# Performance work log

Measured on AMD Instinct MI355X. Metric: run time of the kernel, lower is better.

## Reference

```python
"""Hybrid decoder layer: macaron SwiGLU half-step FFN -> parallel head groups
(sliding-window GQA with attention sinks | Conformer convolution module) sharing one
combined input projection and one output projection -> second macaron half-step FFN.
Post-normalisation with DeepNorm residual scaling: x <- LayerNorm(alpha*x + sublayer(x)).

Inputs : x (BATCH, SEQ, D_MODEL) float32 plus per-layer parameters stacked on a leading DEPTH axis.
Output : (BATCH, SEQ, D_MODEL) float32.
"""
import math
import jax, jax.numpy as jnp
from jax import lax

D_MODEL = 2048
BATCH = 4
SEQ = 2048
DEPTH = 1

HEAD_DIM = 64
N_Q_HEADS = 16
N_KV_HEADS = 2
GQA_GROUP = N_Q_HEADS // N_KV_HEADS
ATTN_WIDTH = N_Q_HEADS * HEAD_DIM
KV_WIDTH = N_KV_HEADS * HEAD_DIM
WINDOW = 128
BLOCK = 128
MIX_WIDTH = D_MODEL
CONV_WIDTH = MIX_WIDTH - ATTN_WIDTH
CONV_KERNEL = 31
IN_WIDTH = ATTN_WIDTH + 2 * KV_WIDTH + 2 * CONV_WIDTH
D_FF = 5632
LN_EPS = 1e-5
DEEPNORM_ALPHA = (2.0 * DEPTH) ** 0.25
DEEPNORM_BETA = (8.0 * DEPTH) ** -0.25
ATTN_SCALE = 1.0 / math.sqrt(HEAD_DIM)


def layer_norm(x, g, b):
    xf = x.astype(jnp.float32)
    mu = jnp.mean(xf, axis=-1, keepdims=True)
    var = jnp.mean(jnp.square(xf - mu), axis=-1, keepdims=True)
    y = (xf - mu) * lax.rsqrt(var + LN_EPS) * g.astype(jnp.float32) + b.astype(jnp.float32)
    return y.astype(x.dtype)


def swiglu_ffn(x, w_gate, w_up, w_down):
    h = jax.nn.silu(x @ w_gate) * (x @ w_up)
    return h @ w_down


def sliding_window_attention_with_sinks(q, k, v, sinks):
    """Causal sliding-window GQA (NoPE) with a learned per-head sink logit in the softmax
    denominator, computed over banded 128-query blocks.
    q: (B,S,Hq,Dh); k,v: (B,S,Hkv,Dh); sinks: (Hq,). Returns (B,S,Hq*Dh)."""
    B, S = q.shape[0], q.shape[1]
    nb = S // BLOCK
    qb = q.reshape(B, nb, BLOCK, N_KV_HEADS, GQA_GROUP, HEAD_DIM)
    pad = ((0, 0), (BLOCK, 0), (0, 0), (0, 0))
    kp = jnp.pad(k, pad).reshape(B, nb + 1, BLOCK, N_KV_HEADS, HEAD_DIM)
    vp = jnp.pad(v, pad).reshape(B, nb + 1, BLOCK, N_KV_HEADS, HEAD_DIM)
    kb = jnp.concatenate([kp[:, :-1], kp[:, 1:]], axis=2)
    vb = jnp.concatenate([vp[:, :-1], vp[:, 1:]], axis=2)
    scores = jnp.einsum('bnqhgd,bnkhd->bnhgqk', qb, kb).astype(jnp.float32) * ATTN_SCALE
    q_rel = jnp.arange(BLOCK)[:, None] + BLOCK
    k_rel = jnp.arange(2 * BLOCK)[None, :]
    delta = q_rel - k_rel
    band = (delta >= 0) & (delta < WINDOW)
    k_abs = jnp.arange(nb)[:, None] * BLOCK - BLOCK + k_rel
    valid = band[None] & (k_abs >= 0)[:, None, :]
    scores = jnp.where(valid[None, :, None, None], scores, jnp.finfo(jnp.float32).min)
    sink = sinks.astype(jnp.float32).reshape(N_KV_HEADS, GQA_GROUP)[None, None, :, :, None, None]
    sink = jnp.broadcast_to(sink, scores.shape[:-1] + (1,))
    probs = jax.nn.softmax(jnp.concatenate([scores, sink], axis=-1), axis=-1)[..., :-1]
    out = jnp.einsum('bnhgqk,bnkhd->bnqhgd', probs.astype(v.dtype), vb)
    return out.reshape(B, S, ATTN_WIDTH)


def conformer_conv_group(u, dw_w, dw_b, ln_g, ln_b):
    """Conformer convolution module on its head group: GLU -> causal depthwise conv (31)
    -> LayerNorm over channels -> swish. The final pointwise projection is the conv
    group's rows of the shared output projection. u: (B,S,2*CONV_WIDTH)."""
    a, gate = jnp.split(u, 2, axis=-1)
    h = a * jax.nn.sigmoid(gate)
    h = lax.conv_general_dilated(
        h, dw_w[:, None, :], window_strides=(1,), padding=[(CONV_KERNEL - 1, 0)],
        dimension_numbers=('NWC', 'WIO', 'NWC'), feature_group_count=CONV_WIDTH) + dw_b
    h = layer_norm(h, ln_g, ln_b)
    return jax.nn.silu(h)


def setup_inputs(seed: int = 0) -> dict:
    key = jax.random.key(seed)
    ks = jax.random.split(key, 24)
    L = DEPTH
    nrm = lambda k, shape, s: jax.random.normal(k, shape, jnp.float32) * s
    gain = lambda k, n: 1.0 + nrm(k, (L, n), 0.02)
    return {
        "x": nrm(ks[0], (BATCH, SEQ, D_MODEL), 1.0),
        "ffn1_w_gate": nrm(ks[1], (L, D_MODEL, D_FF), D_MODEL ** -0.5),
        "ffn1_w_up": nrm(ks[2], (L, D_MODEL, D_FF), D_MODEL ** -0.5),
        "ffn1_w_down": nrm(ks[3], (L, D_FF, D_MODEL), D_FF ** -0.5 * DEEPNORM_BETA),
        "ln1_g": gain(ks[4], D_MODEL),
        "ln1_b": nrm(ks[5], (L, D_MODEL), 0.02),
        "w_in": nrm(ks[6], (L, D_MODEL, IN_WIDTH), D_MODEL ** -0.5),
        "b_in": nrm(ks[7], (L, IN_WIDTH), 0.02),
        "attn_sinks": nrm(ks[8], (L, N_Q_HEADS), 0.5),
        "conv_dw_w": nrm(ks[9], (L, CONV_KERNEL, CONV_WIDTH), CONV_KERNEL ** -0.5),
        "conv_dw_b": nrm(ks[10], (L, CONV_WIDTH), 0.02),
        "conv_ln_g": gain(ks[11], CONV_WIDTH),
        "conv_ln_b": nrm(ks[12], (L, CONV_WIDTH), 0.02),
        "w_out": nrm(ks[13], (L, MIX_WIDTH, D_MODEL), MIX_WIDTH ** -0.5 * DEEPNORM_BETA),
        "b_out": nrm(ks[14], (L, D_MODEL), 0.02),
        "ln2_g": gain(ks[15], D_MODEL),
        "ln2_b": nrm(ks[16], (L, D_MODEL), 0.02),
        "ffn2_w_gate": nrm(ks[17], (L, D_MODEL, D_FF), D_MODEL ** -0.5),
        "ffn2_w_up": nrm(ks[18], (L, D_MODEL, D_FF), D_MODEL ** -0.5),
        "ffn2_w_down": nrm(ks[19], (L, D_FF, D_MODEL), D_FF ** -0.5 * DEEPNORM_BETA),
        "ln3_g": gain(ks[20], D_MODEL),
        "ln3_b": nrm(ks[21], (L, D_MODEL), 0.02),
    }


def reference(x, ffn1_w_gate, ffn1_w_up, ffn1_w_down, ln1_g, ln1_b, w_in, b_in, attn_sinks,
              conv_dw_w, conv_dw_b, conv_ln_g, conv_ln_b, w_out, b_out, ln2_g, ln2_b,
              ffn2_w_gate, ffn2_w_up, ffn2_w_down, ln3_g, ln3_b):
    B, S = x.shape[0], x.shape[1]
    split_points = [ATTN_WIDTH, ATTN_WIDTH + KV_WIDTH, ATTN_WIDTH + 2 * KV_WIDTH]
    for l in range(DEPTH):
        x = layer_norm(DEEPNORM_ALPHA * x + 0.5 * swiglu_ffn(x, ffn1_w_gate[l], ffn1_w_up[l], ffn1_w_down[l]),
                       ln1_g[l], ln1_b[l])
        u = x @ w_in[l] + b_in[l]
        q, k, v, conv_in = jnp.split(u, split_points, axis=-1)
        q = q.reshape(B, S, N_Q_HEADS, HEAD_DIM)
        k = k.reshape(B, S, N_KV_HEADS, HEAD_DIM)
        v = v.reshape(B, S, N_KV_HEADS, HEAD_DIM)
        attn_out = sliding_window_attention_with_sinks(q, k, v, attn_sinks[l])
        conv_out = conformer_conv_group(conv_in, conv_dw_w[l], conv_dw_b[l],
                                        conv_ln_g[l], conv_ln_b[l])
        mixed = jnp.concatenate([attn_out, conv_out], axis=-1) @ w_out[l] + b_out[l]
        x = layer_norm(DEEPNORM_ALPHA * x + mixed, ln2_g[l], ln2_b[l])
        x = layer_norm(DEEPNORM_ALPHA * x + 0.5 * swiglu_ffn(x, ffn2_w_gate[l], ffn2_w_up[l], ffn2_w_down[l]),
                       ln3_g[l], ln3_b[l])
    return x
```

## Files before the change

kernel.hip:

```cpp
#include <hip/hip_runtime.h>
#include <hip/hip_cooperative_groups.h>
#include <cstdio>
#include <cstdint>
namespace cg = cooperative_groups;
namespace pg8 {
#define PG8_LAS __attribute__((address_space(3)))
typedef unsigned short bf16_t;
typedef short bf16x8 __attribute__((ext_vector_type(8)));
typedef float f32x4 __attribute__((ext_vector_type(4)));
typedef unsigned u32x4 __attribute__((ext_vector_type(4)));
constexpr int BM = 256, BK = 64, HALF = 128, HTB = HALF * BK * 2  , STAGE_BYTES = 8 * HTB, NXCD = 8, WGM = 8;

__host__ __device__ __forceinline__ int lds_byte(int r, int c) { const int st = (r >> 4) * 2 + (c >> 5), rr = r & 15, cc = c & 31, ob = rr * 64 + cc * 2; return st * 1024 + (ob ^ (((ob >> 9) & 1) << 5)); }
__host__ __device__ __forceinline__ void stage_rc(int b, int& R, int& C) { const int st = b / 1024, sb = b % 1024, swz = sb ^ (((sb >> 9) & 1) << 5); R = (st >> 1) * 16 + swz / 64; C = (st & 1) * 32 + (swz % 64) / 2; }
__host__ __device__ __forceinline__ int perm32(int rho) { const int n = rho >> 4, i = rho & 15; return 8 * (i >> 2) + 4 * n + (i & 3); }

struct Unit { int pm, pn; };
struct Gemm { const bf16_t* A; const bf16_t* Bt; int M, N, K; };

struct StaticOrder {
    int nM, nN, nwg, G, c;
    __host__ __device__ void init(int M, int N, int G_, int c_) { nM = M / BM; nN = N / BM; nwg = nM * nN; G = G_; c = c_; }
    __host__ __device__ bool next(int i, Unit& u) const {
        const long L = (long)i * G + c; if (L >= nwg) return false;
        int wgid = (int)L; { const int q = nwg / NXCD, r = nwg % NXCD, xcd = wgid % NXCD, off = wgid / NXCD; wgid = (xcd < r ? xcd * (q + 1) : r * (q + 1) + (xcd - r) * q) + off; }
        const int nig = WGM * nN, gid = wgid / nig, fm = gid * WGM, gsz = (nM - fm) < WGM ? (nM - fm) : WGM;
        u.pm = fm + ((wgid % nig) % gsz); u.pn = (wgid % nig) / gsz; return true;
    }
    __device__ __forceinline__ void a_ready(const Unit&) const {}
    __device__ __forceinline__ void done(const Unit&) const {}
};

__device__ __forceinline__ unsigned cvt_pk_bf16(float lo, float hi) { unsigned r; asm volatile("v_cvt_pk_bf16_f32 %0, %1, %2" : "=v"(r) : "v"(lo), "v"(hi)); return r; }
typedef float f32x2 __attribute__((ext_vector_type(2)));
__device__ __forceinline__ float fast_sigmoid(float x) { return __builtin_amdgcn_rcpf(1.0f + __builtin_amdgcn_exp2f(-1.44269504089f * x)); }
struct EpiSwiGLU {
    static constexpr bool PERM = true, AFTER_DRAIN = false;
    bf16_t* O; int ldc;
    __device__ __forceinline__ void operator()(const f32x4 (&acc)[2][2][4][2], const Unit& u, int wr, int wc, int fr, int fq) const {
        const int row0 = u.pm * BM + wr * 64 + fr, col0 = u.pn * HALF + wc * 32 + 8 * fq;
#pragma unroll
        for (int ai = 0; ai < 2; ++ai)
#pragma unroll
            for (int m = 0; m < 4; ++m) {
                float h[8];
#pragma unroll
                for (int n = 0; n < 2; ++n)
#pragma unroll
                    for (int j = 0; j < 4; ++j) { const float g = acc[ai][0][m][n][j], up = acc[ai][1][m][n][j]; h[4 * n + j] = g * fast_sigmoid(g) * up; }
                u32x4 w; w.x = cvt_pk_bf16(h[0], h[1]); w.y = cvt_pk_bf16(h[2], h[3]); w.z = cvt_pk_bf16(h[4], h[5]); w.w = cvt_pk_bf16(h[6], h[7]);
                *(u32x4*)(O + (size_t)(row0 + ai * HALF + m * 16) * ldc + col0) = w; }
    }
};
struct EpiResid {
    static constexpr bool PERM = false, AFTER_DRAIN = false;
    const float* res; float* out; int ldc; const float* bias; float alpha, s;
    __device__ __forceinline__ void operator()(const f32x4 (&acc)[2][2][4][2], const Unit& u, int wr, int wc, int fr, int fq) const {
        const int row0 = u.pm * BM + wr * 64 + fr, col0 = u.pn * BM + wc * 32 + 4 * fq;
        f32x4 bv[2][2];
#pragma unroll
        for (int bj = 0; bj < 2; ++bj)
#pragma unroll
            for (int n = 0; n < 2; ++n) bv[bj][n] = bias ? *(const f32x4*)(bias + col0 + bj * HALF + n * 16) : (f32x4){0.f, 0.f, 0.f, 0.f};
#pragma unroll
        for (int ai = 0; ai < 2; ++ai)
#pragma unroll
            for (int m = 0; m < 4; ++m) { const size_t off = (size_t)(row0 + ai * HALF + m * 16) * ldc + col0;
#pragma unroll
                for (int bj = 0; bj < 2; ++bj)
#pragma unroll
                    for (int n = 0; n < 2; ++n) { const f32x4 r = *(const f32x4*)(res + off + bj * HALF + n * 16);
                        *(f32x4*)(out + off + bj * HALF + n * 16) = r * alpha + (acc[ai][bj][m][n] + bv[bj][n]) * s; }
                asm volatile("" ::: "memory"); }
    }
};
struct EpiInProj {
    static constexpr bool PERM = true, AFTER_DRAIN = false;
    bf16_t* Q; bf16_t* Kb; bf16_t* Vt; bf16_t* Hc; const float* bias;
    __device__ __forceinline__ void operator()(const f32x4 (&acc)[2][2][4][2], const Unit& u, int wr, int wc, int fr, int fq) const {
        const int row0 = u.pm * BM + wr * 64 + fr, cw = wc * 32 + 8 * fq;
        if (u.pn >= 5) {
            const int col0 = (u.pn - 5) * HALF + cw;
            f32x4 ba[2], bg[2];
#pragma unroll
            for (int n = 0; n < 2; ++n) { ba[n] = *(const f32x4*)(bias + 1280 + col0 + 4 * n); bg[n] = *(const f32x4*)(bias + 2304 + col0 + 4 * n); }
#pragma unroll
            for (int ai = 0; ai < 2; ++ai)
#pragma unroll
                for (int m = 0; m < 4; ++m) {
                    float h[8];
#pragma unroll
                    for (int n = 0; n < 2; ++n)
#pragma unroll
                        for (int j = 0; j < 4; ++j) { const float a = acc[ai][0][m][n][j] + ba[n][j], g = acc[ai][1][m][n][j] + bg[n][j]; h[4 * n + j] = a * fast_sigmoid(g); }
                    u32x4 w; w.x = cvt_pk_bf16(h[0], h[1]); w.y = cvt_pk_bf16(h[2], h[3]); w.z = cvt_pk_bf16(h[4], h[5]); w.w = cvt_pk_bf16(h[6], h[7]);
                    *(u32x4*)(Hc + (size_t)(row0 + ai * HALF + m * 16) * 1024 + col0) = w; }
        } else {
            const int bcol0 = u.pn * BM + cw;
            f32x4 bv[2][2];
#pragma unroll
            for (int bj = 0; bj < 2; ++bj)
#pragma unroll
                for (int n = 0; n < 2; ++n) bv[bj][n] = *(const f32x4*)(bias + bcol0 + bj * HALF + 4 * n);
            if (u.pn < 4) {
#pragma unroll
                for (int ai = 0; ai < 2; ++ai)
#pragma unroll
                    for (int m = 0; m < 4; ++m) { bf16_t* rowp = Q + (size_t)(row0 + ai * HALF + m * 16) * 1024 + bcol0;
#pragma unroll
                        for (int bj = 0; bj < 2; ++bj) { const f32x4 v0 = (acc[ai][bj][m][0] + bv[bj][0]) * 0.125f, v1 = (acc[ai][bj][m][1] + bv[bj][1]) * 0.125f;
                            u32x4 w; w.x = cvt_pk_bf16(v0[0], v0[1]); w.y = cvt_pk_bf16(v0[2], v0[3]); w.z = cvt_pk_bf16(v1[0], v1[1]); w.w = cvt_pk_bf16(v1[2], v1[3]);
                            *(u32x4*)(rowp + bj * HALF) = w; } }
            } else {
#pragma unroll
                for (int ai = 0; ai < 2; ++ai)
#pragma unroll
                    for (int m = 0; m < 4; ++m) { const int r = row0 + ai * HALF + m * 16;
                        { const f32x4 v0 = acc[ai][0][m][0] + bv[0][0], v1 = acc[ai][0][m][1] + bv[0][1];
                          u32x4 w; w.x = cvt_pk_bf16(v0[0], v0[1]); w.y = cvt_pk_bf16(v0[2], v0[3]); w.z = cvt_pk_bf16(v1[0], v1[1]); w.w = cvt_pk_bf16(v1[2], v1[3]);
                          *(u32x4*)(Kb + (size_t)r * 128 + cw) = w; }
                        const int b = r >> 11, s = r & 2047;
#pragma unroll
                        for (int n = 0; n < 2; ++n) { const f32x4 v = acc[ai][1][m][n] + bv[1][n];
                            const unsigned p0 = cvt_pk_bf16(v[0], v[1]), p1 = cvt_pk_bf16(v[2], v[3]);
                            const int vc = cw + 4 * n;
                            bf16_t* vp = Vt + ((size_t)(b * 128 + vc) * 2048 + s);
                            vp[0] = (bf16_t)(p0 & 0xffffu); vp[2048] = (bf16_t)(p0 >> 16); vp[4096] = (bf16_t)(p1 & 0xffffu); vp[6144] = (bf16_t)(p1 >> 16); } }
            }
        }
    }
};

template <class Epi, class Sched, bool ALIGN_EPI = false, bool SP2 = false>
__device__ __forceinline__ void gemm_phase(PG8_LAS unsigned char* lds, const Gemm g, const Sched& S, const Epi& E) {
    const int tid = threadIdx.x, wid = __builtin_amdgcn_readfirstlane(tid >> 6), lane = tid & 63, wr = wid >> 2, wc = wid & 3, fr = lane & 15, fq = lane >> 4;
    const int K = g.K, nt = K / BK;
    unsigned voffA[2], voffB[2];
#pragma unroll
    for (int i = 0; i < 2; ++i) { int R, C; stage_rc(tid * 16 + i * 8192, R, C); const int Rb = Epi::PERM ? ((R & ~31) + perm32(R & 31)) : R;
        voffA[i] = (unsigned)(R * K + C) * 2u; voffB[i] = (unsigned)(Rb * K + C) * 2u; }
    const size_t kstep = (size_t)(BK * 2);
    const size_t hstep = (size_t)HALF * K * 2;
    const size_t tstep = 2 * hstep;
    const unsigned ldsw = (unsigned)wid * 1024u;
    const int aoff = lds_byte(wr * 64 + fr, fq * 8), boff = lds_byte(wc * 32 + fr, fq * 8);
#define PG8_SA(b, h) (((b) * 2 + (h)) * HTB)
#define PG8_SB(b, h) ((4 + (b) * 2 + (h)) * HTB)
#define PG8_STAGE(bufoff, gbase, voff) do { _Pragma("unroll") for (int _i = 0; _i < 2; ++_i) \
        __builtin_amdgcn_global_load_lds((const unsigned*)((const char*)(gbase) + (voff)[_i]), (PG8_LAS unsigned*)(lds + (bufoff) + ldsw + _i * 8192), 16, 0, 0); } while (0)
#define PG8_LDA(dst, b, h) do { _Pragma("unroll") for (int m = 0; m < 4; ++m) _Pragma("unroll") for (int k = 0; k < 2; ++k) dst[m][k] = *(const PG8_LAS bf16x8*)(lds + PG8_SA(b, h) + aoff + m * 2048 + k * 1024); } while (0)
#define PG8_LDB(dst, b, h) do { _Pragma("unroll") for (int n = 0; n < 2; ++n) _Pragma("unroll") for (int k = 0; k < 2; ++k) dst[n][k] = *(const PG8_LAS bf16x8*)(lds + PG8_SB(b, h) + boff + n * 2048 + k * 1024); } while (0)
#define PG8_MMA(ai, bj, At, Bt) do { __builtin_amdgcn_s_setprio(1); _Pragma("unroll") for (int m = 0; m < 4; ++m) _Pragma("unroll") for (int n = 0; n < 2; ++n) _Pragma("unroll") for (int k = 0; k < 2; ++k) \
        acc[ai][bj][m][n] = __builtin_amdgcn_mfma_f32_16x16x32_bf16(Bt[n][k], At[m][k], acc[ai][bj][m][n], 0, 0, 0); __builtin_amdgcn_s_setprio(0); } while (0)
#define PG8_WAIT_V(n) asm volatile("s_waitcnt vmcnt(" #n ")" ::: "memory")
#define PG8_WAIT_L(n) asm volatile("s_waitcnt lgkmcnt(" #n ")" ::: "memory")
#define PG8_BAR __builtin_amdgcn_s_barrier()
#define PG8_SCHED __builtin_amdgcn_sched_barrier(0)
    Unit cur, nxt; int ui = 0;
    if (!S.next(0, cur)) return;
    f32x4 acc[2][2][4][2];
#pragma unroll
    for (int a = 0; a < 2; ++a)
#pragma unroll
        for (int b = 0; b < 2; ++b)
#pragma unroll
            for (int m = 0; m < 4; ++m)
#pragma unroll
                for (int n = 0; n < 2; ++n) acc[a][b][m][n] = (f32x4){0.f, 0.f, 0.f, 0.f};
    bf16x8 At[4][2], B0[2][2], B1[2][2];
    const char* cA = (const char*)g.A + (size_t)cur.pm * tstep; const char* cB = (const char*)g.Bt + (size_t)cur.pn * tstep;
    S.a_ready(cur);
    if constexpr (SP2) {
        PG8_STAGE(PG8_SB(0, 0), cB, voffB); PG8_STAGE(PG8_SB(0, 1), cB + hstep, voffB); PG8_STAGE(PG8_SA(0, 0), cA, voffA); PG8_STAGE(PG8_SA(0, 1), cA + hstep, voffA);
        if (wr == 1) PG8_BAR;
        PG8_WAIT_V(2); PG8_BAR;
        PG8_STAGE(PG8_SB(1, 0), cB + kstep, voffB); PG8_STAGE(PG8_SA(1, 0), cA + kstep, voffA); PG8_STAGE(PG8_SB(1, 1), cB + hstep + kstep, voffB);
        PG8_WAIT_V(6); PG8_BAR;
    } else {
        PG8_STAGE(PG8_SB(0, 0), cB, voffB); PG8_STAGE(PG8_SA(0, 0), cA, voffA); PG8_STAGE(PG8_SB(0, 1), cB + hstep, voffB); PG8_STAGE(PG8_SA(0, 1), cA + hstep, voffA);
        if (wr == 1) PG8_BAR;
        PG8_WAIT_V(4); PG8_BAR;
        PG8_STAGE(PG8_SB(1, 0), cB + kstep, voffB); PG8_STAGE(PG8_SA(1, 0), cA + kstep, voffA); PG8_STAGE(PG8_SB(1, 1), cB + hstep + kstep, voffB);
        PG8_WAIT_V(6); PG8_BAR;
    }
    for (;;) {
        const bool has_next = S.next(ui + 1, nxt);
        const char* nA = has_next ? (const char*)g.A + (size_t)nxt.pm * tstep : cA; const char* nB = has_next ? (const char*)g.Bt + (size_t)nxt.pn * tstep : cB;
        for (int t = 0; t < nt; t += 2) {
            const bool last = (t == nt - 2);
            const char* a1 = cA + (size_t)(t + 1) * kstep;
            const char* a2 = last ? nA : cA + (size_t)(t + 2) * kstep; const char* b2 = last ? nB : cB + (size_t)(t + 2) * kstep;
            const char* a3 = a2 + kstep; const char* b3 = b2 + kstep;
            if (last && has_next) S.a_ready(nxt);
            if constexpr (SP2) {
            PG8_LDB(B0, 0, 0); PG8_LDB(B1, 0, 1); PG8_SCHED; PG8_LDA(At, 0, 0); PG8_STAGE(PG8_SA(1, 1), a1 + hstep, voffA);
            PG8_WAIT_V(8); PG8_WAIT_L(0); PG8_BAR; PG8_MMA(0, 0, At, B0); PG8_MMA(0, 1, At, B1); PG8_BAR; PG8_SCHED;
            PG8_LDA(At, 0, 1); PG8_STAGE(PG8_SB(0, 0), b2, voffB); PG8_STAGE(PG8_SB(0, 1), b2 + hstep, voffB); PG8_STAGE(PG8_SA(0, 0), a2, voffA);
            PG8_WAIT_V(8); PG8_WAIT_L(0); PG8_BAR; PG8_MMA(1, 0, At, B0); PG8_MMA(1, 1, At, B1); PG8_BAR; PG8_SCHED;
            PG8_LDB(B0, 1, 0); PG8_LDB(B1, 1, 1); PG8_SCHED; PG8_LDA(At, 1, 0); PG8_STAGE(PG8_SA(0, 1), a2 + hstep, voffA);
            PG8_WAIT_V(8); PG8_WAIT_L(0); PG8_BAR; PG8_MMA(0, 0, At, B0); PG8_MMA(0, 1, At, B1); PG8_BAR; PG8_SCHED;
            PG8_LDA(At, 1, 1); PG8_STAGE(PG8_SB(1, 0), b3, voffB); PG8_STAGE(PG8_SB(1, 1), b3 + hstep, voffB); PG8_STAGE(PG8_SA(1, 0), a3, voffA);
            PG8_WAIT_V(8); PG8_WAIT_L(0); PG8_BAR; PG8_MMA(1, 0, At, B0); PG8_MMA(1, 1, At, B1); PG8_BAR; PG8_SCHED;
            } else {
            PG8_LDB(B0, 0, 0); PG8_SCHED; PG8_LDA(At, 0, 0); PG8_STAGE(PG8_SA(1, 1), a1 + hstep, voffA);
            PG8_WAIT_L(8); PG8_BAR; PG8_WAIT_L(0); PG8_MMA(0, 0, At, B0); PG8_BAR; PG8_SCHED;
            PG8_LDB(B1, 0, 1); PG8_STAGE(PG8_SB(0, 0), b2, voffB);
            PG8_BAR; PG8_WAIT_L(0); PG8_MMA(0, 1, At, B1); PG8_BAR;
            PG8_LDA(At, 0, 1); PG8_STAGE(PG8_SA(0, 0), a2, voffA);
            PG8_BAR; PG8_WAIT_L(0); PG8_MMA(1, 0, At, B0); PG8_BAR; PG8_SCHED;
            PG8_STAGE(PG8_SB(0, 1), b2 + hstep, voffB);
            PG8_WAIT_V(6); PG8_BAR; PG8_MMA(1, 1, At, B1); PG8_BAR;
            PG8_LDB(B0, 1, 0); PG8_SCHED; PG8_LDA(At, 1, 0); PG8_STAGE(PG8_SA(0, 1), a2 + hstep, voffA);
            PG8_WAIT_L(8); PG8_BAR; PG8_WAIT_L(0); PG8_MMA(0, 0, At, B0); PG8_BAR; PG8_SCHED;
            PG8_LDB(B1, 1, 1); PG8_STAGE(PG8_SB(1, 0), b3, voffB);
            PG8_BAR; PG8_WAIT_L(0); PG8_MMA(0, 1, At, B1); PG8_BAR;
            PG8_LDA(At, 1, 1); PG8_STAGE(PG8_SA(1, 0), a3, voffA);
            PG8_BAR; PG8_WAIT_L(0); PG8_MMA(1, 0, At, B0); PG8_BAR; PG8_SCHED;
            PG8_STAGE(PG8_SB(1, 1), b3 + hstep, voffB);
            PG8_WAIT_V(6); PG8_BAR; PG8_MMA(1, 1, At, B1); PG8_BAR;
            }
        }
        if constexpr (ALIGN_EPI) { if (wr == 0) PG8_BAR; }
        if constexpr (!Epi::AFTER_DRAIN) { E(acc, cur, wr, wc, fr, fq); S.done(cur); }
        if (!has_next) break;
#pragma unroll
        for (int a = 0; a < 2; ++a)
#pragma unroll
            for (int b = 0; b < 2; ++b)
#pragma unroll
                for (int m = 0; m < 4; ++m)
#pragma unroll
                    for (int n = 0; n < 2; ++n) acc[a][b][m][n] = (f32x4){0.f, 0.f, 0.f, 0.f};
        cur = nxt; cA = nA; cB = nB; ++ui;
        if constexpr (ALIGN_EPI) { if (wr == 1) PG8_BAR; }
    }
    PG8_WAIT_V(0);
    if constexpr (!ALIGN_EPI) { if (wr == 0) PG8_BAR; }
    PG8_BAR;
    if constexpr (Epi::AFTER_DRAIN) { E.fused(acc, cur, wr, wc, fr, fq, lds, wid, lane); S.done(cur); }
#undef PG8_SA
#undef PG8_SB
#undef PG8_STAGE
#undef PG8_LDA
#undef PG8_LDB
#undef PG8_MMA
#undef PG8_WAIT_V
#undef PG8_WAIT_L
#undef PG8_BAR
#undef PG8_SCHED
}
}

#define LAS __attribute__((address_space(3)))
typedef unsigned short bf16;
typedef unsigned v4u __attribute__((ext_vector_type(4)));
typedef unsigned v2u __attribute__((ext_vector_type(2)));
typedef float f32x4 __attribute__((ext_vector_type(4)));
typedef float f32x2 __attribute__((ext_vector_type(2)));
typedef short bf16x8 __attribute__((ext_vector_type(8)));
#define LDS_WAIT() asm volatile("s_waitcnt lgkmcnt(0)" ::: "memory")

constexpr int NWAVES = 8, NTHR = 512;
constexpr int MTOK = 8192, DM = 2048, FF = 5632, NGU = 2 * FF, NIN = 3328, SEQ = 2048;
constexpr float LN_EPS = 1e-5f, ALPHA = 1.18920711500272f;
constexpr float LOG2E = 1.44269504089f;

constexpr size_t MiB = 1u << 20;
constexpr size_t WS_WGU1 = 1 * MiB, WS_WD1 = 45 * MiB, WS_WIN = 67 * MiB, WS_WOUT = 80 * MiB, WS_WGU2 = 88 * MiB, WS_WD2 = 132 * MiB;
constexpr size_t WS_XB = 154 * MiB;
constexpr size_t WS_H = 186 * MiB;
constexpr size_t WS_Q = 186 * MiB, WS_K = 202 * MiB, WS_VT = 204 * MiB, WS_HC = 206 * MiB, WS_MIX = 222 * MiB;
constexpr size_t WS_END = 274 * MiB;
constexpr size_t WS_BAR = 0, BAR_ZERO_BYTES = 16384;
constexpr int LDS_BYTES = 147456;
constexpr int LDS_BARST_OFF = LDS_BYTES - 64;

__device__ __forceinline__ unsigned pk_bf16(float lo, float hi) { return pg8::cvt_pk_bf16(lo, hi); }
__device__ __forceinline__ float bf_lo(unsigned u) { return __builtin_bit_cast(float, u << 16); }
__device__ __forceinline__ float bf_hi(unsigned u) { return __builtin_bit_cast(float, u & 0xffff0000u); }
__device__ __forceinline__ float wave_sum(float v) {
#pragma unroll
    for (int o = 1; o < 64; o <<= 1) v += __shfl_xor(v, o);
    return v;
}

#define XB_TMO      128
#define XB_XCNT(j)  (256  + 64 * (j))
#define XB_XSUB(j)  (1280 + 64 * (j))
#define XB_XGEN(j)  (2304 + 64 * (j))
#define XB_TOP      3328
#define XB_TOPGEN   3392
#define XCD_BAR_WORDS 3456
#define XB_SPIN_CAP (1u << 18)

__device__ __forceinline__ unsigned xb_ld(unsigned* p)              { return __hip_atomic_load(p, __ATOMIC_RELAXED, __HIP_MEMORY_SCOPE_AGENT); }
__device__ __forceinline__ unsigned xb_add(unsigned* p, unsigned v) { return __hip_atomic_fetch_add(p, v, __ATOMIC_RELAXED, __HIP_MEMORY_SCOPE_AGENT); }
__device__ __forceinline__ unsigned xb_xcc_id() { return (unsigned)__builtin_amdgcn_s_getreg((3 << 11) | 20) & 0xFu; }
#define XB_SPIN(cond, bar) do { unsigned _sp = 0; while (cond) { __builtin_amdgcn_s_sleep(1); \
    if ((++_sp & 255u) == 0u) { if (xb_ld(&(bar)[XB_TMO])) break; if (_sp > XB_SPIN_CAP) { atomicAdd(&(bar)[XB_TMO], 1u); break; } } } } while (0)

struct XcdBarrier {
    unsigned* bar; unsigned x;
    volatile LAS unsigned* st;
};

__device__ __forceinline__ XcdBarrier xcd_barrier_post(unsigned* bar, volatile LAS unsigned* st) {
    XcdBarrier b; b.bar = bar; b.x = xb_xcc_id(); b.st = st;
    if (threadIdx.x == 0) (void)xb_add(&bar[XB_XCNT(b.x)], 1u);
    return b;
}
__device__ __forceinline__ void xcd_barrier_complete(unsigned* bar, unsigned x, unsigned& nloc, unsigned& nx) {
    const unsigned G = gridDim.x * gridDim.y * gridDim.z;
    unsigned sum, cnt, mine, sp = 0u;
    for (;;) {
        sum = 0u; cnt = 0u; mine = 0u;
#pragma unroll
        for (unsigned j = 0; j < 16; ++j) { const unsigned c = xb_ld(&bar[XB_XCNT(j)]); sum += c; cnt += (c > 0u) ? 1u : 0u; mine = (j == x) ? c : mine; }
        if (sum == G) break;
        __builtin_amdgcn_s_sleep(1);
        if ((++sp & 255u) == 0u) { if (xb_ld(&bar[XB_TMO])) break; if (sp > XB_SPIN_CAP) { atomicAdd(&bar[XB_TMO], 1u); break; } }
    }
    nloc = mine > 0u ? mine : 1u; nx = cnt > 0u ? cnt : 1u;
}

__device__ __forceinline__ void xcd_barrier(const XcdBarrier& b) {
    asm volatile("s_waitcnt vmcnt(0)" ::: "memory");
    __syncthreads();
    if (threadIdx.x == 0) {
        unsigned* bar = b.bar;
        __builtin_amdgcn_s_waitcnt(0);
        unsigned nloc = b.st[0], nx = b.st[1];
        if (nloc == 0u) { xcd_barrier_complete(bar, b.x, nloc, nx); b.st[0] = nloc; b.st[1] = nx; }
        const unsigned old = xb_add(&bar[XB_XSUB(b.x)], 1u);
        const unsigned gen = old / nloc;
        if (old + 1u == (gen + 1u) * nloc) {
            __builtin_amdgcn_fence(__ATOMIC_RELEASE, "agent");
            asm volatile("s_waitcnt vmcnt(0)" ::: "memory");
            const unsigned og = xb_add(&bar[XB_TOP], 1u);
            const unsigned tg = og / nx;
            if (og + 1u == (tg + 1u) * nx) xb_add(&bar[XB_TOPGEN], 1u);
            else XB_SPIN(xb_ld(&bar[XB_TOPGEN]) == tg, bar);
            __builtin_amdgcn_fence(__ATOMIC_ACQUIRE, "agent");
            xb_add(&bar[XB_XGEN(b.x)], 1u);
            asm volatile("s_waitcnt vmcnt(0)" ::: "memory");
        } else {
            XB_SPIN(xb_ld(&bar[XB_XGEN(b.x)]) == gen, bar);
            __builtin_amdgcn_fence(__ATOMIC_ACQUIRE, "agent");
            asm volatile("s_waitcnt vmcnt(0)" ::: "memory");
        }
    }
    __syncthreads();
}


__device__ __forceinline__ void transpose_item(const float* W, int K, int N, bf16* WT, int k0, int n0, int drow0, LAS float* scr, int lane) {
    f32x4 v[16];
    const float* src = W + (size_t)(k0 + (lane >> 4)) * N + n0 + 4 * (lane & 15);
#pragma unroll
    for (int i = 0; i < 16; ++i) v[i] = *(const f32x4*)(src + (size_t)(4 * i) * N);
#pragma unroll
    for (int i = 0; i < 16; ++i) { LAS float* d = scr + (4 * i + (lane >> 4)) * 65 + 4 * (lane & 15); d[0] = v[i][0]; d[1] = v[i][1]; d[2] = v[i][2]; d[3] = v[i][3]; }
    LDS_WAIT();
    const int c = lane & 7;
#pragma unroll
    for (int j = 0; j < 8; ++j) { const int n = (lane >> 3) + 8 * j; const LAS float* s = scr + (8 * c) * 65 + n;
        v4u o; o.x = pk_bf16(s[0], s[65]); o.y = pk_bf16(s[2 * 65], s[3 * 65]); o.z = pk_bf16(s[4 * 65], s[5 * 65]); o.w = pk_bf16(s[6 * 65], s[7 * 65]);
        *(v4u*)(WT + (size_t)(drow0 + n) * K + k0 + 8 * c) = o; }
    LDS_WAIT();
}
struct Ptrs {
    const float *x, *g1, *u1, *d1, *ln1g, *ln1b, *win, *bin, *sinks, *cw, *cb, *clg, *clb, *wout, *bout, *ln2g, *ln2b, *g2, *u2, *d2, *ln3g, *ln3b;
    float* out; unsigned char* ws;
};
__device__ __forceinline__ void p0_prologue(const Ptrs& P, LAS unsigned char* lds, int gw, int NGW, int wave, int lane) {
    LAS float* scr = (LAS float*)(lds + wave * 16640);
    constexpr int I_GU = (DM / 64) * (FF / 64), I_DN = I_GU, I_IN = (DM / 64) * (NIN / 64), I_OUT = (DM / 64) * (DM / 64);
    constexpr int NITEMS = 6 * I_GU + I_IN + I_OUT;
    for (int it = gw; it < NITEMS; it += NGW) {
        int r = it;
        if (r < 3 * I_GU) {
            const int which = r / I_GU; r -= which * I_GU;
            if (which < 2) { const int kb = r / (FF / 64), nb = r % (FF / 64), n0 = 64 * nb;
                transpose_item(which == 0 ? P.g1 : P.u1, DM, FF, (bf16*)(P.ws + WS_WGU1), 64 * kb, n0, (n0 >> 7) * 256 + which * 128 + (n0 & 127), scr, lane); }
            else { const int kb = r / (DM / 64), nb = r % (DM / 64); transpose_item(P.d1, FF, DM, (bf16*)(P.ws + WS_WD1), 64 * kb, 64 * nb, 64 * nb, scr, lane); }
            continue; }
        r -= 3 * I_GU;
        if (r < I_IN) { const int kb = r / (NIN / 64), nb = r % (NIN / 64), n0 = 64 * nb;
            int dr = n0;
            if (n0 >= 2304) { const int c = n0 - 2304; dr = 1280 + (c >> 7) * 256 + 128 + (c & 127); }
            else if (n0 >= 1280) { const int c = n0 - 1280; dr = 1280 + (c >> 7) * 256 + (c & 127); }
            transpose_item(P.win, DM, NIN, (bf16*)(P.ws + WS_WIN), 64 * kb, n0, dr, scr, lane); continue; }
        r -= I_IN;
        if (r < I_OUT) { const int kb = r / (DM / 64), nb = r % (DM / 64); transpose_item(P.wout, DM, DM, (bf16*)(P.ws + WS_WOUT), 64 * kb, 64 * nb, 64 * nb, scr, lane); continue; }
        r -= I_OUT;
        {   const int which = r / I_GU; r -= which * I_GU;
            if (which < 2) { const int kb = r / (FF / 64), nb = r % (FF / 64), n0 = 64 * nb;
                transpose_item(which == 0 ? P.g2 : P.u2, DM, FF, (bf16*)(P.ws + WS_WGU2), 64 * kb, n0, (n0 >> 7) * 256 + which * 128 + (n0 & 127), scr, lane); }
            else { const int kb = r / (DM / 64), nb = r % (DM / 64); transpose_item(P.d2, FF, DM, (bf16*)(P.ws + WS_WD2), 64 * kb, 64 * nb, 64 * nb, scr, lane); } }
    }
    bf16* XB = (bf16*)(P.ws + WS_XB);
    for (size_t i = (size_t)gw * 64 + lane; i < (size_t)MTOK * DM / 8; i += (size_t)NGW * 64) {
        const f32x4 a = *(const f32x4*)(P.x + 8 * i), b = *(const f32x4*)(P.x + 8 * i + 4);
        v4u o; o.x = pk_bf16(a[0], a[1]); o.y = pk_bf16(a[2], a[3]); o.z = pk_bf16(b[0], b[1]); o.w = pk_bf16(b[2], b[3]);
        *(v4u*)(XB + 8 * i) = o; }
}

__device__ __forceinline__ void ln_rows(float* X, bf16* XB, const float* g, const float* b, int gw, int NGW, int lane, bool write_bf) {
    for (int row = gw; row < MTOK; row += NGW) {
        f32x4* xr = (f32x4*)(X + (size_t)row * DM) + lane;
        f32x4 v[8]; float s = 0.f;
#pragma unroll
        for (int j = 0; j < 8; ++j) { v[j] = xr[64 * j]; s += (v[j][0] + v[j][1]) + (v[j][2] + v[j][3]); }
        const float mean = wave_sum(s) * (1.f / DM); float s2 = 0.f;
#pragma unroll
        for (int j = 0; j < 8; ++j) { v[j] = v[j] - mean; s2 += (v[j][0] * v[j][0] + v[j][1] * v[j][1]) + (v[j][2] * v[j][2] + v[j][3] * v[j][3]); }
        const float rstd = 1.f / sqrtf(wave_sum(s2) * (1.f / DM) + LN_EPS);
        v2u* o8 = (v2u*)(XB + (size_t)row * DM) + lane;
#pragma unroll
        for (int j = 0; j < 8; ++j) { const f32x4 gg = *((const f32x4*)g + lane + 64 * j), bb = *((const f32x4*)b + lane + 64 * j);
            const f32x4 y = v[j] * rstd * gg + bb; xr[64 * j] = y;
            if (write_bf) { v2u w; w.x = pk_bf16(y[0], y[1]); w.y = pk_bf16(y[2], y[3]); o8[64 * j] = w; } }
    }
}

__device__ __forceinline__ void attn_item(const bf16* Q, const bf16* Kb, const bf16* Vt, const float* sinks, bf16* MIX, int item, int wave, int lane) {
    const int kvh = item & 1, qblk = (item >> 1) & 63, b = item >> 7;
    const int head = kvh * 8 + wave, fr = lane & 15, fq = lane >> 4;
    const int q0 = qblk * 32, kb0 = q0 - 128;
    const size_t tok0 = (size_t)b * SEQ;
    bf16x8 qf[2][2];
#pragma unroll
    for (int qt = 0; qt < 2; ++qt)
#pragma unroll
        for (int ks = 0; ks < 2; ++ks) qf[qt][ks] = *(const bf16x8*)(Q + (tok0 + q0 + 16 * qt + fr) * 1024 + head * 64 + 32 * ks + 8 * fq);
    f32x4 s[2][9];
#pragma unroll
    for (int kt = 0; kt < 10; ++kt) {
        int key = kb0 + 16 * kt + fr; key = key < 0 ? 0 : key;
        const bf16* kp = Kb + (tok0 + key) * 128 + kvh * 64 + 8 * fq;
        const bf16x8 k0 = *(const bf16x8*)kp, k1 = *(const bf16x8*)(kp + 32);
        if (kt <= 8) { f32x4 z = {0.f, 0.f, 0.f, 0.f}; z = __builtin_amdgcn_mfma_f32_16x16x32_bf16(k0, qf[0][0], z, 0, 0, 0); s[0][kt] = __builtin_amdgcn_mfma_f32_16x16x32_bf16(k1, qf[0][1], z, 0, 0, 0); }
        if (kt >= 1) { f32x4 z = {0.f, 0.f, 0.f, 0.f}; z = __builtin_amdgcn_mfma_f32_16x16x32_bf16(k0, qf[1][0], z, 0, 0, 0); s[1][kt - 1] = __builtin_amdgcn_mfma_f32_16x16x32_bf16(k1, qf[1][1], z, 0, 0, 0); }
    }
    const float sink = sinks[head];
    float linv[2]; unsigned pk[2][10][2];
#pragma unroll
    for (int qt = 0; qt < 2; ++qt) {
        const int q = q0 + 16 * qt + fr;
        float m = sink;
#pragma unroll
        for (int i = 0; i < 9; ++i)
#pragma unroll
            for (int r = 0; r < 4; ++r) { const int key = kb0 + 16 * (i + qt) + 4 * fq + r, dl = q - key;
                const bool valid = (key >= 0) && (dl >= 0) && (dl < 128);
                const float sv = valid ? s[qt][i][r] : -1e30f; s[qt][i][r] = sv; m = fmaxf(m, sv); }
        m = fmaxf(m, __shfl_xor(m, 16)); m = fmaxf(m, __shfl_xor(m, 32));
        float sum = 0.f;
#pragma unroll
        for (int i = 0; i < 9; ++i) { float p[4];
#pragma unroll
            for (int r = 0; r < 4; ++r) { p[r] = __builtin_amdgcn_exp2f((s[qt][i][r] - m) * LOG2E); sum += p[r]; }
            pk[qt][i + qt][0] = pk_bf16(p[0], p[1]); pk[qt][i + qt][1] = pk_bf16(p[2], p[3]); }
        pk[qt][qt == 0 ? 9 : 0][0] = 0u; pk[qt][qt == 0 ? 9 : 0][1] = 0u;
        sum += __shfl_xor(sum, 16); sum += __shfl_xor(sum, 32);
        sum += __builtin_amdgcn_exp2f((sink - m) * LOG2E);
        linv[qt] = 1.0f / sum;
    }
    f32x4 o[2][4];
#pragma unroll
    for (int qt = 0; qt < 2; ++qt)
#pragma unroll
        for (int dt = 0; dt < 4; ++dt) o[qt][dt] = (f32x4){0.f, 0.f, 0.f, 0.f};
#pragma unroll
    for (int kk = 0; kk < 5; ++kk) {
        int k1 = kb0 + 32 * kk + 4 * fq, k2 = k1 + 16; k1 = k1 < 0 ? 0 : k1; k2 = k2 < 0 ? 0 : k2;
        bf16x8 pf[2];
#pragma unroll
        for (int qt = 0; qt < 2; ++qt) { const v4u t = {pk[qt][2 * kk][0], pk[qt][2 * kk][1], pk[qt][2 * kk + 1][0], pk[qt][2 * kk + 1][1]}; pf[qt] = __builtin_bit_cast(bf16x8, t); }
#pragma unroll
        for (int dt = 0; dt < 4; ++dt) {
            const bf16* vrow = Vt + (size_t)(b * 128 + kvh * 64 + 16 * dt + fr) * SEQ;
            const v2u a0 = *(const v2u*)(vrow + k1), a1 = *(const v2u*)(vrow + k2);
            const v4u t = {a0.x, a0.y, a1.x, a1.y}; const bf16x8 af = __builtin_bit_cast(bf16x8, t);
            o[0][dt] = __builtin_amdgcn_mfma_f32_16x16x32_bf16(af, pf[0], o[0][dt], 0, 0, 0);
            o[1][dt] = __builtin_amdgcn_mfma_f32_16x16x32_bf16(af, pf[1], o[1][dt], 0, 0, 0);
        }
    }
#pragma unroll
    for (int qt = 0; qt < 2; ++qt)
#pragma unroll
        for (int dt = 0; dt < 4; ++dt) { const f32x4 y = o[qt][dt] * linv[qt];
            v2u w; w.x = pk_bf16(y[0], y[1]); w.y = pk_bf16(y[2], y[3]);
            *(v2u*)(MIX + (tok0 + q0 + 16 * qt + fr) * DM + head * 64 + 16 * dt + 4 * fq) = w; }
}

template <int X>
__device__ __forceinline__ void conv_x(f32x2 (&acc)[32], const f32x2 (&w)[31], const bf16* hc, int t0, int s0) {
    const int sx = s0 - 30 + X, off = sx < 0 ? -sx : 0;
    unsigned hv = *(const unsigned*)(hc + (size_t)(t0 - 30 + X + off) * 1024);
    hv = sx < 0 ? 0u : hv;
    const f32x2 h = {bf_lo(hv), bf_hi(hv)};
#pragma unroll
    for (int i = 0; i < 32; ++i) if (X - i >= 0 && X - i <= 30) acc[i] += w[X - i] * h;
    if constexpr (X + 1 < 62) conv_x<X + 1>(acc, w, hc, t0, s0);
}
__device__ __forceinline__ void conv_tile(const bf16* Hc, const float* dw_w, const float* dw_b, const float* lng, const float* lnb, bf16* MIX, int tile, LAS float* red, int tid, int wave, int lane) {
    const int t0 = tile * 32, s0 = t0 & (SEQ - 1), c = 2 * tid;
    f32x2 w[31];
#pragma unroll
    for (int j = 0; j < 31; ++j) w[j] = *(const f32x2*)(dw_w + j * 1024 + c);
    f32x2 acc[32];
    { const f32x2 bias = *(const f32x2*)(dw_b + c);
#pragma unroll
      for (int i = 0; i < 32; ++i) acc[i] = bias; }
    conv_x<0>(acc, w, Hc + c, t0, s0);
    float vals[64];
#pragma unroll
    for (int i = 0; i < 32; ++i) { vals[i] = acc[i].x + acc[i].y; vals[32 + i] = acc[i].x * acc[i].x + acc[i].y * acc[i].y; }
#define RS_STEP(H) { const bool up = (lane & (H)) != 0; _Pragma("unroll") for (int i = 0; i < (H); ++i) { const float keep = up ? vals[i + (H)] : vals[i], send = up ? vals[i] : vals[i + (H)]; vals[i] = keep + __shfl_xor(send, (H)); } }
    RS_STEP(32) RS_STEP(16) RS_STEP(8) RS_STEP(4) RS_STEP(2) RS_STEP(1)
#undef RS_STEP
    __syncthreads();
    red[wave * 64 + lane] = vals[0];
    __syncthreads();
    if (tid < 64) { float t = 0.f;
#pragma unroll
        for (int w8 = 0; w8 < 8; ++w8) t += red[w8 * 64 + tid];
        red[512 + tid] = t; }
    __syncthreads();
    const f32x2 gg = *(const f32x2*)(lng + c), bb = *(const f32x2*)(lnb + c);
#pragma unroll
    for (int i = 0; i < 32; ++i) {
        const float mean = red[512 + i] * (1.f / 1024.f); float var = red[512 + 32 + i] * (1.f / 1024.f) - mean * mean; var = var < 0.f ? 0.f : var;
        const float rstd = 1.f / sqrtf(var + LN_EPS);
        const float y0 = (acc[i].x - mean) * rstd * gg.x + bb.x, y1 = (acc[i].y - mean) * rstd * gg.y + bb.y;
        *(unsigned*)(MIX + (size_t)(t0 + i) * DM + 1024 + c) = pk_bf16(y0 * pg8::fast_sigmoid(y0), y1 * pg8::fast_sigmoid(y1));
    }
}

struct Args { const float* in[22]; float* out; unsigned char* ws; int ph_lo, ph_hi, coop, pad; };
constexpr int N_PHASES = 11;
__global__ void __launch_bounds__(NTHR, 2) fwd_kernel(Args a) {
    extern __shared__ __attribute__((aligned(16))) unsigned char lds_raw[];
    LAS unsigned char* lds = (LAS unsigned char*)lds_raw;
    cg::grid_group grid = cg::this_grid();
    const int tid = threadIdx.x, lane = tid & 63, wave = __builtin_amdgcn_readfirstlane(tid >> 6);
    const int G = gridDim.x, gw = blockIdx.x * NWAVES + wave, NGW = G * NWAVES;
    Ptrs P;
    P.x = a.in[0]; P.g1 = a.in[1]; P.u1 = a.in[2]; P.d1 = a.in[3]; P.ln1g = a.in[4]; P.ln1b = a.in[5]; P.win = a.in[6]; P.bin = a.in[7]; P.sinks = a.in[8];
    P.cw = a.in[9]; P.cb = a.in[10]; P.clg = a.in[11]; P.clb = a.in[12]; P.wout = a.in[13]; P.bout = a.in[14]; P.ln2g = a.in[15]; P.ln2b = a.in[16];
    P.g2 = a.in[17]; P.u2 = a.in[18]; P.d2 = a.in[19]; P.ln3g = a.in[20]; P.ln3b = a.in[21]; P.out = a.out; P.ws = a.ws;
    unsigned char* ws = a.ws;
    bf16* XB = (bf16*)(ws + WS_XB); bf16* HB = (bf16*)(ws + WS_H);
    bf16* QB = (bf16*)(ws + WS_Q); bf16* KB = (bf16*)(ws + WS_K); bf16* VT = (bf16*)(ws + WS_VT); bf16* HC = (bf16*)(ws + WS_HC); bf16* MIX = (bf16*)(ws + WS_MIX);
    const int lo = a.ph_lo, hi = a.ph_hi;
    volatile LAS unsigned* barst = (volatile LAS unsigned*)(lds + LDS_BARST_OFF);
    if (tid < 2) barst[tid] = 0u;
    __syncthreads();
    XcdBarrier xbar; xbar.bar = (unsigned*)(ws + WS_BAR); xbar.x = 0; xbar.st = barst;
    if (a.coop) xbar = xcd_barrier_post((unsigned*)(ws + WS_BAR), barst);
#define IN(k) (lo <= (k) && (k) < hi)
#define SEAM(k) do { if (a.coop && IN(k) && IN((k) + 1)) { if ((k) == 0) grid.sync(); else xcd_barrier(xbar); } } while (0)

    if (IN(0)) { p0_prologue(P, lds, gw, NGW, wave, lane); }
    SEAM(0);
    if (IN(1)) {
        pg8::Gemm g{XB, (const bf16*)(ws + WS_WGU1), MTOK, NGU, DM}; pg8::StaticOrder S; S.init(MTOK, NGU, G, (int)blockIdx.x);
        pg8::EpiSwiGLU E{HB, FF};
        pg8::gemm_phase<pg8::EpiSwiGLU, pg8::StaticOrder, true, true>(lds, g, S, E); }
    SEAM(1);
    if (IN(2)) {
        pg8::Gemm g{HB, (const bf16*)(ws + WS_WD1), MTOK, DM, FF}; pg8::StaticOrder S; S.init(MTOK, DM, G, (int)blockIdx.x);
        pg8::EpiResid E{P.x, P.out, DM, nullptr, ALPHA, 0.5f};
        pg8::gemm_phase<pg8::EpiResid, pg8::StaticOrder, true, true>(lds, g, S, E); }
    SEAM(2);
    if (IN(3)) { ln_rows(P.out, XB, P.ln1g, P.ln1b, gw, NGW, lane, true); }
    SEAM(3);
    if (IN(4)) {
        pg8::Gemm g{XB, (const bf16*)(ws + WS_WIN), MTOK, NIN, DM}; pg8::StaticOrder S; S.init(MTOK, NIN, G, (int)blockIdx.x);
        pg8::EpiInProj E{QB, KB, VT, HC, P.bin};
        pg8::gemm_phase<pg8::EpiInProj, pg8::StaticOrder, true, true>(lds, g, S, E); }
    SEAM(4);
    if (IN(5)) {
        for (int it = blockIdx.x; it < 512; it += G) attn_item(QB, KB, VT, P.sinks, MIX, it, wave, lane);
        for (int t = blockIdx.x; t < MTOK / 32; t += G) conv_tile(HC, P.cw, P.cb, P.clg, P.clb, MIX, t, (LAS float*)lds, tid, wave, lane); }
    SEAM(5);
    if (IN(6)) {
        pg8::Gemm g{MIX, (const bf16*)(ws + WS_WOUT), MTOK, DM, DM}; pg8::StaticOrder S; S.init(MTOK, DM, G, (int)blockIdx.x);
        pg8::EpiResid E{P.out, P.out, DM, P.bout, ALPHA, 1.0f};
        pg8::gemm_phase<pg8::EpiResid, pg8::StaticOrder, true, true>(lds, g, S, E); }
    SEAM(6);
    if (IN(7)) { ln_rows(P.out, XB, P.ln2g, P.ln2b, gw, NGW, lane, true); }
    SEAM(7);
    if (IN(8)) {
        pg8::Gemm g{XB, (const bf16*)(ws + WS_WGU2), MTOK, NGU, DM}; pg8::StaticOrder S; S.init(MTOK, NGU, G, (int)blockIdx.x);
        pg8::EpiSwiGLU E{HB, FF};
        pg8::gemm_phase<pg8::EpiSwiGLU, pg8::StaticOrder, true, true>(lds, g, S, E); }
    SEAM(8);
    if (IN(9)) {
        pg8::Gemm g{HB, (const bf16*)(ws + WS_WD2), MTOK, DM, FF}; pg8::StaticOrder S; S.init(MTOK, DM, G, (int)blockIdx.x);
        pg8::EpiResid E{P.out, P.out, DM, nullptr, ALPHA, 0.5f};
        pg8::gemm_phase<pg8::EpiResid, pg8::StaticOrder, true, true>(lds, g, S, E); }
    SEAM(9);
    if (IN(10)) { ln_rows(P.out, XB, P.ln3g, P.ln3b, gw, NGW, lane, false); }
#undef IN
#undef SEAM
}

#ifndef N_LAUNCH_MODE
#define N_LAUNCH_MODE 1
#endif
extern "C" void kernel_launch(void* const* d_in, const int* in_sizes, int n_in, void* d_out, int out_size, void* d_ws, size_t ws_size, hipStream_t stream) {
    static int ready = 0;
    if (ready == 0) {
        if (n_in != 22 || out_size != MTOK * DM || ws_size < WS_END) { fprintf(stderr, "kernel_launch: unexpected shapes (n_in %d, out %d, ws %zu)\n", n_in, out_size, ws_size); ready = -1; return; }
        if (hipFuncSetAttribute((const void*)fwd_kernel, hipFuncAttributeMaxDynamicSharedMemorySize, LDS_BYTES) != hipSuccess) { fprintf(stderr, "kernel_launch: hipFuncSetAttribute failed\n"); ready = -1; return; }
        int per_cu = 0;
        if (hipOccupancyMaxActiveBlocksPerMultiprocessor(&per_cu, (const void*)fwd_kernel, NTHR, LDS_BYTES) != hipSuccess || per_cu < 1) fprintf(stderr, "kernel_launch: occupancy query says %d\n", per_cu);
        (void)hipGetLastError();
        ready = 1;
    }
    if (ready < 0) return;
    if (hipMemsetAsync((char*)d_ws + WS_BAR, 0, BAR_ZERO_BYTES, stream) != hipSuccess) { fprintf(stderr, "kernel_launch: memset of barrier words failed\n"); return; }
    Args a{};
    for (int i = 0; i < 22; ++i) a.in[i] = (const float*)d_in[i];
    a.out = (float*)d_out; a.ws = (unsigned char*)d_ws;
#if N_LAUNCH_MODE == 1
    a.ph_lo = 0; a.ph_hi = N_PHASES; a.coop = 1;
    void* args[] = {&a};
    hipError_t e = hipLaunchCooperativeKernel((const void*)fwd_kernel, dim3(256), dim3(NTHR), args, LDS_BYTES, stream);
    if (e != hipSuccess) fprintf(stderr, "kernel_launch: cooperative launch failed: %s\n", hipGetErrorString(e));
#else
    for (int p = 0; p < N_PHASES; ++p) { a.ph_lo = p; a.ph_hi = p + 1; a.coop = 0;
        hipLaunchKernelGGL(fwd_kernel, dim3(256), dim3(NTHR), LDS_BYTES, stream, a); }
#endif
}
```

Baseline: 1.375 ms.

## Spread weight conversion across phases to overlap with GEMM tail idle blocks

Splits the up-front fp32-to-bf16 weight transpose prologue into four jobs. Only the first FFN gate/up conversion stays in the prologue. The down, input-projection and output-projection weights are converted by blocks that sit idle after the first SwiGLU GEMM, the second FFN gate/up by idle blocks after the input projection, and the second down projection after attention/conv. The grid.sync at seam 0 is also replaced by the cheaper XCD barrier, with an optional grid.sync at kernel start. This shortens the serial prologue by hiding conversion in GEMM tail imbalance. It depends on the hardcoded block-index thresholds matching the tile counts, and it adds work inside phases that may stretch them.

```diff
diff --git a/kernel.hip b/kernel.hip
--- a/kernel.hip
+++ b/kernel.hip
@@ -372,32 +372,30 @@
     const float *x, *g1, *u1, *d1, *ln1g, *ln1b, *win, *bin, *sinks, *cw, *cb, *clg, *clb, *wout, *bout, *ln2g, *ln2b, *g2, *u2, *d2, *ln3g, *ln3b;
     float* out; unsigned char* ws;
 };
-__device__ __forceinline__ void p0_prologue(const Ptrs& P, LAS unsigned char* lds, int gw, int NGW, int wave, int lane) {
+__device__ __forceinline__ void convert_job(const Ptrs& P, int job, LAS unsigned char* lds, int lw, int NLW, int wave, int lane) {
     LAS float* scr = (LAS float*)(lds + wave * 16640);
     constexpr int I_GU = (DM / 64) * (FF / 64), I_DN = I_GU, I_IN = (DM / 64) * (NIN / 64), I_OUT = (DM / 64) * (DM / 64);
-    constexpr int NITEMS = 6 * I_GU + I_IN + I_OUT;
-    for (int it = gw; it < NITEMS; it += NGW) {
-        int r = it;
-        if (r < 3 * I_GU) {
-            const int which = r / I_GU; r -= which * I_GU;
-            if (which < 2) { const int kb = r / (FF / 64), nb = r % (FF / 64), n0 = 64 * nb;
-                transpose_item(which == 0 ? P.g1 : P.u1, DM, FF, (bf16*)(P.ws + WS_WGU1), 64 * kb, n0, (n0 >> 7) * 256 + which * 128 + (n0 & 127), scr, lane); }
-            else { const int kb = r / (DM / 64), nb = r % (DM / 64); transpose_item(P.d1, FF, DM, (bf16*)(P.ws + WS_WD1), 64 * kb, 64 * nb, 64 * nb, scr, lane); }
-            continue; }
-        r -= 3 * I_GU;
-        if (r < I_IN) { const int kb = r / (NIN / 64), nb = r % (NIN / 64), n0 = 64 * nb;
-            int dr = n0;
-            if (n0 >= 2304) { const int c = n0 - 2304; dr = 1280 + (c >> 7) * 256 + 128 + (c & 127); }
-            else if (n0 >= 1280) { const int c = n0 - 1280; dr = 1280 + (c >> 7) * 256 + (c & 127); }
-            transpose_item(P.win, DM, NIN, (bf16*)(P.ws + WS_WIN), 64 * kb, n0, dr, scr, lane); continue; }
-        r -= I_IN;
-        if (r < I_OUT) { const int kb = r / (DM / 64), nb = r % (DM / 64); transpose_item(P.wout, DM, DM, (bf16*)(P.ws + WS_WOUT), 64 * kb, 64 * nb, 64 * nb, scr, lane); continue; }
-        r -= I_OUT;
-        {   const int which = r / I_GU; r -= which * I_GU;
-            if (which < 2) { const int kb = r / (FF / 64), nb = r % (FF / 64), n0 = 64 * nb;
-                transpose_item(which == 0 ? P.g2 : P.u2, DM, FF, (bf16*)(P.ws + WS_WGU2), 64 * kb, n0, (n0 >> 7) * 256 + which * 128 + (n0 & 127), scr, lane); }
-            else { const int kb = r / (DM / 64), nb = r % (DM / 64); transpose_item(P.d2, FF, DM, (bf16*)(P.ws + WS_WD2), 64 * kb, 64 * nb, 64 * nb, scr, lane); } }
-    }
+    if (job == 0 || job == 2) {
+        const float* Wg = job == 0 ? P.g1 : P.g2; const float* Wu = job == 0 ? P.u1 : P.u2; bf16* dst = (bf16*)(P.ws + (job == 0 ? WS_WGU1 : WS_WGU2));
+        for (int it = lw; it < 2 * I_GU; it += NLW) { const int which = it >= I_GU, r = it - which * I_GU, kb = r / (FF / 64), nb = r % (FF / 64), n0 = 64 * nb;
+            transpose_item(which ? Wu : Wg, DM, FF, dst, 64 * kb, n0, (n0 >> 7) * 256 + which * 128 + (n0 & 127), scr, lane); }
+    } else if (job == 1) {
+        for (int it = lw; it < I_DN + I_IN + I_OUT; it += NLW) { int r = it;
+            if (r < I_DN) { const int kb = r / (DM / 64), nb = r % (DM / 64); transpose_item(P.d1, FF, DM, (bf16*)(P.ws + WS_WD1), 64 * kb, 64 * nb, 64 * nb, scr, lane); continue; }
+            r -= I_DN;
+            if (r < I_IN) { const int kb = r / (NIN / 64), nb = r % (NIN / 64), n0 = 64 * nb;
+                int dr = n0;
+                if (n0 >= 2304) { const int c = n0 - 2304; dr = 1280 + (c >> 7) * 256 + 128 + (c & 127); }
+                else if (n0 >= 1280) { const int c = n0 - 1280; dr = 1280 + (c >> 7) * 256 + (c & 127); }
+                transpose_item(P.win, DM, NIN, (bf16*)(P.ws + WS_WIN), 64 * kb, n0, dr, scr, lane); continue; }
+            r -= I_IN;
+            { const int kb = r / (DM / 64), nb = r % (DM / 64); transpose_item(P.wout, DM, DM, (bf16*)(P.ws + WS_WOUT), 64 * kb, 64 * nb, 64 * nb, scr, lane); } }
+    } else {
+        for (int it = lw; it < I_DN; it += NLW) { const int kb = it / (DM / 64), nb = it % (DM / 64); transpose_item(P.d2, FF, DM, (bf16*)(P.ws + WS_WD2), 64 * kb, 64 * nb, 64 * nb, scr, lane); }
+    }
+}
+__device__ __forceinline__ void p0_prologue(const Ptrs& P, LAS unsigned char* lds, int gw, int NGW, int wave, int lane) {
+    convert_job(P, 0, lds, gw, NGW, wave, lane);
     bf16* XB = (bf16*)(P.ws + WS_XB);
     for (size_t i = (size_t)gw * 64 + lane; i < (size_t)MTOK * DM / 8; i += (size_t)NGW * 64) {
         const f32x4 a = *(const f32x4*)(P.x + 8 * i), b = *(const f32x4*)(P.x + 8 * i + 4);
@@ -560,14 +558,17 @@
     XcdBarrier xbar; xbar.bar = (unsigned*)(ws + WS_BAR); xbar.x = 0; xbar.st = barst;
     if (a.coop) xbar = xcd_barrier_post((unsigned*)(ws + WS_BAR), barst);
 #define IN(k) (lo <= (k) && (k) < hi)
-#define SEAM(k) do { if (a.coop && IN(k) && IN((k) + 1)) { if ((k) == 0) grid.sync(); else xcd_barrier(xbar); } } while (0)
+#define SEAM(k) do { if (a.coop && IN(k) && IN((k) + 1)) xcd_barrier(xbar); } while (0)
+    if (a.pad != 0) grid.sync();
 
     if (IN(0)) { p0_prologue(P, lds, gw, NGW, wave, lane); }
     SEAM(0);
     if (IN(1)) {
         pg8::Gemm g{XB, (const bf16*)(ws + WS_WGU1), MTOK, NGU, DM}; pg8::StaticOrder S; S.init(MTOK, NGU, G, (int)blockIdx.x);
         pg8::EpiSwiGLU E{HB, FF};
-        pg8::gemm_phase<pg8::EpiSwiGLU, pg8::StaticOrder, true, true>(lds, g, S, E); }
+        pg8::gemm_phase<pg8::EpiSwiGLU, pg8::StaticOrder, true, true>(lds, g, S, E);
+        if (a.coop) { if (blockIdx.x >= 128) convert_job(P, 1, lds, (blockIdx.x - 128) * NWAVES + wave, 128 * NWAVES, wave, lane); }
+        else convert_job(P, 1, lds, gw, NGW, wave, lane); }
     SEAM(1);
     if (IN(2)) {
         pg8::Gemm g{HB, (const bf16*)(ws + WS_WD1), MTOK, DM, FF}; pg8::StaticOrder S; S.init(MTOK, DM, G, (int)blockIdx.x);
@@ -579,11 +580,15 @@
     if (IN(4)) {
         pg8::Gemm g{XB, (const bf16*)(ws + WS_WIN), MTOK, NIN, DM}; pg8::StaticOrder S; S.init(MTOK, NIN, G, (int)blockIdx.x);
         pg8::EpiInProj E{QB, KB, VT, HC, P.bin};
-        pg8::gemm_phase<pg8::EpiInProj, pg8::StaticOrder, true, true>(lds, g, S, E); }
+        pg8::gemm_phase<pg8::EpiInProj, pg8::StaticOrder, true, true>(lds, g, S, E);
+        if (a.coop) { if (blockIdx.x >= 160) convert_job(P, 2, lds, (blockIdx.x - 160) * NWAVES + wave, 96 * NWAVES, wave, lane); }
+        else convert_job(P, 2, lds, gw, NGW, wave, lane); }
     SEAM(4);
     if (IN(5)) {
         for (int it = blockIdx.x; it < 512; it += G) attn_item(QB, KB, VT, P.sinks, MIX, it, wave, lane);
-        for (int t = blockIdx.x; t < MTOK / 32; t += G) conv_tile(HC, P.cw, P.cb, P.clg, P.clb, MIX, t, (LAS float*)lds, tid, wave, lane); }
+        for (int t = blockIdx.x; t < MTOK / 32; t += G) conv_tile(HC, P.cw, P.cb, P.clg, P.clb, MIX, t, (LAS float*)lds, tid, wave, lane);
+        __syncthreads();
+        convert_job(P, 3, lds, gw, NGW, wave, lane); }
     SEAM(5);
     if (IN(6)) {
         pg8::Gemm g{MIX, (const bf16*)(ws + WS_WOUT), MTOK, DM, DM}; pg8::StaticOrder S; S.init(MTOK, DM, G, (int)blockIdx.x);
```

Result: faster. 1.322 ms (-3.9%).
